# Kernel tuning notes

Measured on AMD Instinct MI355X. Metric: run time of the kernel, lower is better.

Reference implementation:

```python
import math
import jax, jax.numpy as jnp
from jax import lax
import numpy as np

D_MODEL = 2048
BATCH = 4
SEQ = 4096
DEPTH = 4

HEAD_DIM = 64
N_MIX_HEADS = D_MODEL // HEAD_DIM
A_Q_HEADS = N_MIX_HEADS // 2
A_KV_HEADS = A_Q_HEADS // 4
A_WINDOW = 128
B_Q_HEADS = N_MIX_HEADS - A_Q_HEADS
B_KV_HEADS = 2
NSA_CMP_LEN = 32
NSA_CMP_STRIDE = 16
NSA_CMP_HIDDEN = 4 * HEAD_DIM
NSA_SEL_LEN = 64
NSA_TOP_N = 16
NSA_WINDOW = 512
NSA_FORCE_SCORE = 1.0e4
C_HEADS = N_MIX_HEADS
D_FF = 4 * D_MODEL
REL_BUCKETS = 32
REL_MAX_DIST = 1024
REL_HEADS = A_Q_HEADS + B_Q_HEADS
Q_BLOCK = 128
RMS_EPS = 1e-6
ATTN_SCALE = HEAD_DIM ** -0.5
EVEN_SIZES = (A_Q_HEADS * HEAD_DIM, A_KV_HEADS * HEAD_DIM, A_KV_HEADS * HEAD_DIM, B_Q_HEADS * HEAD_DIM) + (B_KV_HEADS * HEAD_DIM,) * 6 + (3 * B_Q_HEADS,)
EVEN_IN = sum(EVEN_SIZES)
EVEN_MIX = (A_Q_HEADS + B_Q_HEADS) * HEAD_DIM
C_MIX = C_HEADS * HEAD_DIM
ODD_IN = 3 * C_MIX + C_HEADS


def rms_norm(x, g):
    xf = x.astype(jnp.float32)
    y = xf * lax.rsqrt(jnp.mean(xf * xf, axis=-1, keepdims=True) + RMS_EPS)
    return (y * g.astype(jnp.float32)).astype(x.dtype)


def rel_bucket(dist):
    n = jnp.maximum(dist, 0)
    max_exact = REL_BUCKETS // 2
    nf = jnp.maximum(n, 1).astype(jnp.float32)
    large = max_exact + (jnp.log(nf / max_exact) / math.log(REL_MAX_DIST / max_exact) * (REL_BUCKETS - max_exact)).astype(jnp.int32)
    return jnp.where(n < max_exact, n, jnp.minimum(large, REL_BUCKETS - 1))


def head_bias(tab, dist, g, r):
    b = tab[rel_bucket(dist)]
    return jnp.moveaxis(b, -1, 0).reshape(g, r, *dist.shape)


def masked_softmax(s, mask):
    s = jnp.where(mask, s.astype(jnp.float32), -jnp.inf)
    m = jnp.max(s, axis=-1, keepdims=True)
    m = jnp.where(jnp.isfinite(m), m, 0.0)
    e = jnp.exp(s - m)
    return e / jnp.maximum(jnp.sum(e, axis=-1, keepdims=True), 1e-30)


def sink_softmax(s, mask, sink):
    s = jnp.where(mask, s.astype(jnp.float32), -jnp.inf)
    m = jnp.maximum(jnp.max(s, axis=-1, keepdims=True), sink)
    e = jnp.exp(s - m)
    return e / (jnp.sum(e, axis=-1, keepdims=True) + jnp.exp(sink - m))


def swa_sink_attention(q, k, v, sinks, tab):
    B, T = q.shape[0], q.shape[1]
    G, R = A_KV_HEADS, A_Q_HEADS // A_KV_HEADS
    nb = T // Q_BLOCK
    n_prev = -(-A_WINDOW // Q_BLOCK)
    n_keys = (n_prev + 1) * Q_BLOCK

    def band(t):
        tp = jnp.pad(t, ((0, 0), (n_prev * Q_BLOCK, 0), (0, 0), (0, 0)))
        parts = [tp[:, j * Q_BLOCK:j * Q_BLOCK + T].reshape(B, nb, Q_BLOCK, G, HEAD_DIM) for j in range(n_prev + 1)]
        return jnp.concatenate(parts, axis=2)

    kb, vb = band(k), band(v)
    qb = q.reshape(B, nb, Q_BLOCK, G, R, HEAD_DIM)
    kk = jnp.arange(n_keys)
    dist = jnp.arange(Q_BLOCK)[:, None] + n_prev * Q_BLOCK - kk[None, :]
    kpos = jnp.arange(nb)[:, None] * Q_BLOCK - n_prev * Q_BLOCK + kk[None, :]
    mask = ((dist >= 0) & (dist < A_WINDOW))[None] & (kpos >= 0)[:, None, :]
    s = jnp.einsum('bnqgrd,bnkgd->bgrnqk', qb, kb) * ATTN_SCALE
    s = s.astype(jnp.float32) + head_bias(tab, dist, G, R)[:, :, None]
    p = sink_softmax(s, mask, sinks.astype(jnp.float32).reshape(G, R, 1, 1, 1))
    o = jnp.einsum('bgrnqk,bnkgd->bnqgrd', p.astype(v.dtype), vb)
    return o.reshape(B, T, A_Q_HEADS * HEAD_DIM)


def nsa_compress(kv, pe, w1, w2):
    T = kv.shape[1]
    n_cmp = (T - NSA_CMP_LEN) // NSA_CMP_STRIDE + 1
    idx = (jnp.arange(n_cmp) * NSA_CMP_STRIDE)[:, None] + jnp.arange(NSA_CMP_LEN)[None, :]
    blocks = kv[:, idx] + pe[None, None, :, None, :]
    hid = jax.nn.gelu(jnp.einsum('bnlgd,ldf->bngf', blocks, w1.reshape(NSA_CMP_LEN, HEAD_DIM, NSA_CMP_HIDDEN)))
    return jnp.einsum('bngf,fd->bngd', hid, w2)


def nsa_attention(q, k_c, v_c, k_s, v_s, k_w, v_w, gates, tab):
    B, T = q.shape[0], q.shape[1]
    G, R = B_KV_HEADS, B_Q_HEADS // B_KV_HEADS
    nb = T // Q_BLOCK
    NC = k_c.shape[1]
    NS = T // NSA_SEL_LEN
    top_n = min(NSA_TOP_N, NS)
    cstart = jnp.arange(NC) * NSA_CMP_STRIDE
    cend = cstart + NSA_CMP_LEN - 1
    sstart = jnp.arange(NS) * NSA_SEL_LEN
    overlap = ((cstart[:, None] < sstart[None, :] + NSA_SEL_LEN) & (cstart[:, None] + NSA_CMP_LEN > sstart[None, :])).astype(jnp.float32)
    tab_g = jnp.transpose(tab.reshape(REL_BUCKETS, G, R), (1, 0, 2))
    g_ids = jnp.arange(G)[None, :, None, None]
    ks_blk = jnp.transpose(k_s.reshape(B, NS, NSA_SEL_LEN, G, HEAD_DIM), (0, 3, 1, 2, 4))
    vs_blk = jnp.transpose(v_s.reshape(B, NS, NSA_SEL_LEN, G, HEAD_DIM), (0, 3, 1, 2, 4))
    kw_pad = jnp.pad(k_w, ((0, 0), (NSA_WINDOW, 0), (0, 0), (0, 0)))
    vw_pad = jnp.pad(v_w, ((0, 0), (NSA_WINDOW, 0), (0, 0), (0, 0)))
    take_blocks = jax.vmap(jax.vmap(lambda blk, ix: blk[ix]))
    q_blocks = jnp.transpose(q.reshape(B, nb, Q_BLOCK, G, R, HEAD_DIM), (1, 0, 2, 3, 4, 5))
    g_blocks = jnp.transpose(gates.reshape(B, nb, Q_BLOCK, G, R, 3), (1, 0, 2, 3, 4, 5))
    blk_ids = jnp.arange(NS)

    def one_block(args):
        i, qb, gb = args
        qpos = i * Q_BLOCK + jnp.arange(Q_BLOCK)
        dc = qpos[:, None] - cend[None, :]
        s_c = jnp.einsum('bqgrd,bcgd->bgrqc', qb, k_c) * ATTN_SCALE
        p_c = masked_softmax(s_c.astype(jnp.float32) + head_bias(tab, dc, G, R), dc >= 0)
        o_c = jnp.einsum('bgrqc,bcgd->bqgrd', p_c.astype(v_c.dtype), v_c)
        imp = jnp.einsum('bgrqc,cs->bgqs', p_c, overlap)
        cur = qpos // NSA_SEL_LEN
        forced = (blk_ids[None, :] == 0) | (blk_ids[None, :] == cur[:, None]) | (blk_ids[None, :] == cur[:, None] - 1)
        future = sstart[None, :] > qpos[:, None]
        imp = jnp.where(future, -jnp.inf, jnp.where(forced, NSA_FORCE_SCORE, imp))
        top_val, top_idx = lax.top_k(imp, top_n)
        n_sel = top_n * NSA_SEL_LEN
        ks = take_blocks(ks_blk, top_idx).reshape(B, G, Q_BLOCK, n_sel, HEAD_DIM)
        vs = take_blocks(vs_blk, top_idx).reshape(B, G, Q_BLOCK, n_sel, HEAD_DIM)
        kpos_s = (top_idx[..., None] * NSA_SEL_LEN + jnp.arange(NSA_SEL_LEN)).reshape(B, G, Q_BLOCK, n_sel)
        ds = qpos[None, None, :, None] - kpos_s
        mask_s = jnp.repeat(jnp.isfinite(top_val), NSA_SEL_LEN, axis=-1) & (ds >= 0)
        bias_s = jnp.moveaxis(tab_g[g_ids, rel_bucket(ds)], -1, 2)
        s_s = jnp.einsum('bqgrd,bgqkd->bgrqk', qb, ks) * ATTN_SCALE
        p_s = masked_softmax(s_s.astype(jnp.float32) + bias_s, mask_s[:, :, None])
        o_s = jnp.einsum('bgrqk,bgqkd->bqgrd', p_s.astype(vs.dtype), vs)
        kw = lax.dynamic_slice_in_dim(kw_pad, i * Q_BLOCK, Q_BLOCK + NSA_WINDOW, axis=1)
        vw = lax.dynamic_slice_in_dim(vw_pad, i * Q_BLOCK, Q_BLOCK + NSA_WINDOW, axis=1)
        kpos_w = i * Q_BLOCK - NSA_WINDOW + jnp.arange(Q_BLOCK + NSA_WINDOW)
        dw = qpos[:, None] - kpos_w[None, :]
        mask_w = (dw >= 0) & (dw < NSA_WINDOW) & (kpos_w >= 0)[None, :]
        s_w = jnp.einsum('bqgrd,bkgd->bgrqk', qb, kw) * ATTN_SCALE
        p_w = masked_softmax(s_w.astype(jnp.float32) + head_bias(tab, dw, G, R), mask_w)
        o_w = jnp.einsum('bgrqk,bkgd->bqgrd', p_w.astype(vw.dtype), vw)
        g = jax.nn.sigmoid(gb.astype(jnp.float32)).astype(qb.dtype)
        o = g[..., 0:1] * o_c + g[..., 1:2] * o_s + g[..., 2:3] * o_w
        return o.reshape(B, Q_BLOCK, B_Q_HEADS * HEAD_DIM)

    out = lax.map(one_block, (jnp.arange(nb), q_blocks, g_blocks))
    return jnp.transpose(out, (1, 0, 2, 3)).reshape(B, T, B_Q_HEADS * HEAD_DIM)


def forgetting_attention(q, k, v, f_logit):
    B, T, H = q.shape[0], q.shape[1], q.shape[2]
    nb = T // Q_BLOCK
    c = jnp.moveaxis(jnp.cumsum(jax.nn.log_sigmoid(f_logit.astype(jnp.float32)), axis=1), 1, 2)
    q_blocks = jnp.transpose(q.reshape(B, nb, Q_BLOCK, H, HEAD_DIM), (1, 0, 2, 3, 4))
    c_blocks = jnp.transpose(c.reshape(B, H, nb, Q_BLOCK), (2, 0, 1, 3))
    kpos = jnp.arange(T)

    def one_block(args):
        i, qb, cq = args
        qpos = i * Q_BLOCK + jnp.arange(Q_BLOCK)
        s = jnp.einsum('bqhd,bkhd->bhqk', qb, k).astype(jnp.float32) * ATTN_SCALE
        s = s + cq[..., None] - c[:, :, None, :]
        p = masked_softmax(s, kpos[None, :] <= qpos[:, None])
        return jnp.einsum('bhqk,bkhd->bqhd', p.astype(v.dtype), v)

    out = lax.map(one_block, (jnp.arange(nb), q_blocks, c_blocks))
    return jnp.transpose(out, (1, 0, 2, 3, 4)).reshape(B, T, H * HEAD_DIM)


def even_mixer(h, w_in, w_out, sinks, pe_k, pe_v, ck_w1, ck_w2, cv_w1, cv_w2, rel_bias):
    B, T = h.shape[0], h.shape[1]
    splits = [int(s) for s in np.cumsum(EVEN_SIZES)[:-1]]
    qa, ka, va, qb, kc, vc, ksl, vsl, kwn, vwn, gt = jnp.split(h @ w_in, splits, axis=-1)
    heads = lambda t, n: t.reshape(B, T, n, HEAD_DIM)
    a_out = swa_sink_attention(heads(qa, A_Q_HEADS), heads(ka, A_KV_HEADS), heads(va, A_KV_HEADS), sinks, rel_bias[:, :A_Q_HEADS])
    k_cmp = nsa_compress(heads(kc, B_KV_HEADS), pe_k, ck_w1, ck_w2)
    v_cmp = nsa_compress(heads(vc, B_KV_HEADS), pe_v, cv_w1, cv_w2)
    b_out = nsa_attention(heads(qb, B_Q_HEADS), k_cmp, v_cmp, heads(ksl, B_KV_HEADS), heads(vsl, B_KV_HEADS), heads(kwn, B_KV_HEADS), heads(vwn, B_KV_HEADS), gt, rel_bias[:, A_Q_HEADS:])
    return jnp.concatenate([a_out, b_out], axis=-1) @ w_out


def odd_mixer(h, w_in, w_out, f_bias):
    B, T = h.shape[0], h.shape[1]
    q, k, v, f = jnp.split(h @ w_in, [C_MIX, 2 * C_MIX, 3 * C_MIX], axis=-1)
    heads = lambda t: t.reshape(B, T, C_HEADS, HEAD_DIM)
    return forgetting_attention(heads(q), heads(k), heads(v), f + f_bias) @ w_out


def setup_inputs(seed: int = 0) -> dict:
    key = jax.random.key(seed)
    ks = jax.random.split(key, 20)
    ne = (DEPTH + 1) // 2
# ... rest of the reference not shown
```

## Files before the change

### kernel.hip

```cpp
#include <hip/hip_runtime.h>
#include <hip/hip_cooperative_groups.h>
#include <cstdio>
#include <cstdint>
#include <cmath>
namespace cg = cooperative_groups;
__device__ __forceinline__ int mk_ltid() { int t = threadIdx.x; asm volatile("" : "+v"(t)); return t; }
__device__ __forceinline__ int mk_bid() { int t = blockIdx.x; asm volatile("" : "+s"(t)); return t; }
__device__ __forceinline__ int mk_grid() { int t = gridDim.x; asm volatile("" : "+s"(t)); return t; }
namespace pg8 {
#define PG8_LAS __attribute__((address_space(3)))
typedef unsigned short bf16_t;
typedef short bf16x8 __attribute__((ext_vector_type(8)));
typedef float f32x4 __attribute__((ext_vector_type(4)));
typedef unsigned u32x4 __attribute__((ext_vector_type(4)));
constexpr int BM = 256, BK = 64, HALF = 128, HTB = HALF * BK * 2  , STAGE_BYTES = 8 * HTB, NXCD = 8, WGM = 8;

__host__ __device__ __forceinline__ int lds_byte(int r, int c) { const int st = (r >> 4) * 2 + (c >> 5), rr = r & 15, cc = c & 31, ob = rr * 64 + cc * 2; return st * 1024 + (ob ^ (((ob >> 9) & 1) << 5)); }
__host__ __device__ __forceinline__ void stage_rc(int b, int& R, int& C) { const int st = b / 1024, sb = b % 1024, swz = sb ^ (((sb >> 9) & 1) << 5); R = (st >> 1) * 16 + swz / 64; C = (st & 1) * 32 + (swz % 64) / 2; }
__host__ __device__ __forceinline__ int perm32(int rho) { const int n = rho >> 4, i = rho & 15; return 8 * (i >> 2) + 4 * n + (i & 3); }

struct Unit { int pm, pn; };
struct Gemm { const bf16_t* A; const bf16_t* Bt; int M, N, K; };

struct StaticOrder {
    int nM, nN, nwg, G, c;
    __host__ __device__ void init(int M, int N, int G_, int c_) { nM = M / BM; nN = N / BM; nwg = nM * nN; G = G_; c = c_; }
    __host__ __device__ bool next(int i, Unit& u) const {
        const long L = (long)i * G + c; if (L >= nwg) return false;
        int wgid = (int)L; { const int q = nwg / NXCD, r = nwg % NXCD, xcd = wgid % NXCD, off = wgid / NXCD; wgid = (xcd < r ? xcd * (q + 1) : r * (q + 1) + (xcd - r) * q) + off; }
        const int nig = WGM * nN, gid = wgid / nig, fm = gid * WGM, gsz = (nM - fm) < WGM ? (nM - fm) : WGM;
        u.pm = fm + ((wgid % nig) % gsz); u.pn = (wgid % nig) / gsz; return true;
    }
    __device__ __forceinline__ void a_ready(const Unit&) const {}
    __device__ __forceinline__ void done(const Unit&) const {}
};

__device__ __forceinline__ unsigned cvt_pk_bf16(float lo, float hi) { unsigned r; asm volatile("v_cvt_pk_bf16_f32 %0, %1, %2" : "=v"(r) : "v"(lo), "v"(hi)); return r; }
typedef float f32x2 __attribute__((ext_vector_type(2)));
template <int ACT  > struct EpiBf16 {
    static constexpr bool PERM = true, AFTER_DRAIN = false;
    bf16_t* O; int ldc;
    __device__ __forceinline__ void operator()(const f32x4 (&acc)[2][2][4][2], const Unit& u, int wr, int wc, int fr, int fq) const {
        const int row0 = u.pm * BM + wr * 64 + fr; const int col0 = u.pn * BM + wc * 32 + 8 * fq;
#pragma unroll
        for (int ai = 0; ai < 2; ++ai)
#pragma unroll
            for (int m = 0; m < 4; ++m) { bf16_t* rowp = O + (size_t)(row0 + ai * HALF + m * 16) * ldc + col0;
#pragma unroll
                for (int bj = 0; bj < 2; ++bj) { f32x4 v0 = acc[ai][bj][m][0], v1 = acc[ai][bj][m][1];
                    if (ACT == 2) {
#pragma unroll
                        for (int e = 0; e < 4; ++e) { float a = v0[e] > 0.f ? v0[e] : 0.f; v0[e] = a * a; float b = v1[e] > 0.f ? v1[e] : 0.f; v1[e] = b * b; } }
                    u32x4 w; w.x = cvt_pk_bf16(v0[0], v0[1]); w.y = cvt_pk_bf16(v0[2], v0[3]); w.z = cvt_pk_bf16(v1[0], v1[1]); w.w = cvt_pk_bf16(v1[2], v1[3]);
                    *(u32x4*)(rowp + bj * HALF) = w; } }
    }
};
struct EpiRes {
    static constexpr bool PERM = false, AFTER_DRAIN = false;
    const float* base; float* out; int ldc;
    __device__ __forceinline__ void operator()(const f32x4 (&acc)[2][2][4][2], const Unit& u, int wr, int wc, int fr, int fq) const {
        const int row0 = u.pm * BM + wr * 64 + fr; const int col0 = u.pn * BM + wc * 32 + 4 * fq;
#pragma unroll
        for (int ai = 0; ai < 2; ++ai)
#pragma unroll
            for (int m = 0; m < 4; ++m) { const size_t off = (size_t)(row0 + ai * HALF + m * 16) * ldc + col0;
#pragma unroll
                for (int bj = 0; bj < 2; ++bj)
#pragma unroll
                    for (int n = 0; n < 2; ++n) { const f32x4 b = *(const f32x4*)(base + off + bj * HALF + n * 16); *(f32x4*)(out + off + bj * HALF + n * 16) = b + acc[ai][bj][m][n]; } }
    }
};
template <class Epi, class Sched, bool ALIGN_EPI = false, bool SP2 = false>
__device__ __forceinline__ void gemm_phase(PG8_LAS unsigned char* lds, const Gemm g, const Sched& S, const Epi& E) {
    const int tid = mk_ltid(), wid = __builtin_amdgcn_readfirstlane(tid >> 6), lane = tid & 63, wr = wid >> 2, wc = wid & 3, fr = lane & 15, fq = lane >> 4;
    const int K = g.K, nt = K / BK;
    unsigned voffA[2], voffB[2];
#pragma unroll
    for (int i = 0; i < 2; ++i) { int R, C; stage_rc(tid * 16 + i * 8192, R, C); const int Rb = Epi::PERM ? ((R & ~31) + perm32(R & 31)) : R;
        voffA[i] = (unsigned)(R * K + C) * 2u; voffB[i] = (unsigned)(Rb * K + C) * 2u; }
    const size_t kstep = (size_t)(BK * 2);
    const size_t hstep = (size_t)HALF * K * 2;
    const size_t tstep = 2 * hstep;
    const unsigned ldsw = (unsigned)wid * 1024u;
    const int aoff = lds_byte(wr * 64 + fr, fq * 8), boff = lds_byte(wc * 32 + fr, fq * 8);
#define PG8_SA(b, h) (((b) * 2 + (h)) * HTB)
#define PG8_SB(b, h) ((4 + (b) * 2 + (h)) * HTB)
#define PG8_STAGE(bufoff, gbase, voff) do { _Pragma("unroll") for (int _i = 0; _i < 2; ++_i) \
        __builtin_amdgcn_global_load_lds((const unsigned*)((const char*)(gbase) + (voff)[_i]), (PG8_LAS unsigned*)(lds + (bufoff) + ldsw + _i * 8192), 16, 0, 0); } while (0)
#define PG8_LDA(dst, b, h) do { _Pragma("unroll") for (int m = 0; m < 4; ++m) _Pragma("unroll") for (int k = 0; k < 2; ++k) dst[m][k] = *(const PG8_LAS bf16x8*)(lds + PG8_SA(b, h) + aoff + m * 2048 + k * 1024); } while (0)
#define PG8_LDB(dst, b, h) do { _Pragma("unroll") for (int n = 0; n < 2; ++n) _Pragma("unroll") for (int k = 0; k < 2; ++k) dst[n][k] = *(const PG8_LAS bf16x8*)(lds + PG8_SB(b, h) + boff + n * 2048 + k * 1024); } while (0)
#define PG8_MMA(ai, bj, At, Bt) do { __builtin_amdgcn_s_setprio(1); _Pragma("unroll") for (int m = 0; m < 4; ++m) _Pragma("unroll") for (int n = 0; n < 2; ++n) _Pragma("unroll") for (int k = 0; k < 2; ++k) \
// ... 368 lines not shown
        __builtin_amdgcn_sched_barrier(0); \
        if (actc_) { if (VAR != 1) softmax_step(C0, C1, oT, m, l, sc.rowok(tc)); if (VAR != 2) pv_mma(vf_, C0, C1, oT); else { oT[0] = oT[0] + C0 * __builtin_bit_cast(v2u, vf_[3])[0]; oT[1] = oT[1] + C1 * __builtin_bit_cast(v2u, vf_[9])[1]; } } \
        if (actn_) sc.apply(N0, N1, tn, AUXL + b1_ * 64); \
        tc = tn; tn = tnn; tnn = t3_; bi = b1_; \
        if (tc < 0) break; }
    for (;;) {
        ATT_STEP(a0, a1, b0, b1)
        ATT_STEP(b0, b1, a0, a1)
    }
#undef ATT_STEP
}
struct RangeSeq { int cur, last; __device__ __forceinline__ int pop() { const int t = cur; if (t > last) return -1; cur = t + 1; return t; } };
struct MaskSeq { unsigned long long rem; __device__ __forceinline__ int pop() { if (rem == 0ull) return -1; const int t = __builtin_ctzll(rem); rem &= rem - 1ull; return t; } };

__device__ __forceinline__ void cumsum_phase(LAS unsigned char* lds, const bf16_t* QKV, const float* fb, float* CL2) {
    const int tid = mk_ltid(), lane = tid & 63, wave = tid >> 6;
    LAS float* wtot = (LAS float*)lds;
    for (int u = mk_bid(); u < NB * 32; u += mk_grid()) {
        const int b = u >> 5, h = u & 31; const float bias = fb[h];
        float v[8]; float run = 0.f;
#pragma unroll
        for (int i = 0; i < 8; ++i) { const int t = tid * 8 + i; const float x = bf2f(QKV[(size_t)(b * SEQ + t) * ODD_PAD + O_F + h]) + bias;
            const float ls = fminf(x, 0.f) - log1pf(expf(-fabsf(x))); run += ls; v[i] = run; }
        float inc = run;
#pragma unroll
        for (int o = 1; o < 64; o <<= 1) { const float t = __shfl_up(inc, o); if (lane >= o) inc += t; }
        __syncthreads();
        if (lane == 63) wtot[wave] = inc;
        __syncthreads();
        float off = inc - run;
        for (int w2 = 0; w2 < wave; ++w2) off += wtot[w2];
        float* o = CL2 + (size_t)u * SEQ + tid * 8;
#pragma unroll
        for (int i = 0; i < 8; ++i) o[i] = (v[i] + off) * LOG2E;
    }
}

struct FoxSc {
    int qw0, qpos, hi;
    __device__ __forceinline__ bool active(int t) const { return 64 * t <= qw0 + 31; }
    __device__ __forceinline__ bool rowok(int) const { return true; }
    __device__ __forceinline__ void apply(v16f& p0, v16f& p1, int t, const LAS float* aux) const {
        const LAS float* kbp = aux + 4 * hi;
        v16f c0, c1;
#pragma unroll
        for (int g = 0; g < 4; ++g) {
            const v4f x0 = *(const LAS v4f*)(kbp + 8 * g), x1 = *(const LAS v4f*)(kbp + 32 + 8 * g);
#pragma unroll
            for (int e = 0; e < 4; ++e) { c0[4 * g + e] = x0[e]; c1[4 * g + e] = x1[e]; }
        }
        p0 = p0 * C1 - c0; p1 = p1 * C1 - c1;
        if (64 * t + 63 > qw0) {
#pragma unroll
            for (int r = 0; r < 16; ++r) { const int kv = 64 * t + crow(r, hi);
                if (kv > qpos) p0[r] = -INFINITY; if (kv + 32 > qpos) p1[r] = -INFINITY; }
        }
    }
};

template <int VAR = 0>
__device__ __forceinline__ void fox_phase(LAS unsigned char* lds, const bf16_t* QKV, const float* CL2, bf16_t* AO) {
    const int w = __builtin_amdgcn_readfirstlane(mk_ltid() >> 6);
    for (int j = mk_bid(); j < NB * 32 * 16; j += mk_grid()) {
        const int tid = mk_ltid(), lane = tid & 63, r32 = lane & 31, hi = lane >> 5;
        const int rr = j >> 7, bh = j & 127, i2 = rr >> 1; int sel = rr & 1; if (i2 & 1) sel ^= 1;
        const int qb = 15 - (2 * i2 + sel), b = bh >> 5, h = bh & 31;
        const int q0 = qb * 256, qw0 = q0 + 32 * w, qpos = qw0 + r32;
        const bf16_t* Qg = QKV + (size_t)(b * SEQ + qpos) * ODD_PAD + O_Q + h * 64 + hi * 8;
        v8s qf[4];
#pragma unroll
        for (int s = 0; s < 4; ++s) qf[s] = *(const v8s*)(Qg + s * 16);
        const bf16_t* Kg = QKV + (size_t)(b * SEQ) * ODD_PAD + O_K + h * 64;
        const bf16_t* Vg = QKV + (size_t)(b * SEQ) * ODD_PAD + O_V + h * 64;
        v16f oT[2];
#pragma unroll
        for (int r = 0; r < 16; ++r) { oT[0][r] = 0.f; oT[1][r] = 0.f; }
        float m = -INFINITY, l = 0.f;
        const FoxSc sc{qw0, qpos, hi};
        attn_engine<true, VAR>(lds, Kg, Vg, ODD_PAD, CL2 + (size_t)(b * 32 + h) * SEQ, RangeSeq{0, (q0 + 256) / 64 - 1}, qf, oT, m, l, sc, tid, lane);
        l += __shfl_xor(l, 32);
        const float inv = 1.f / l;
        oT[0] = oT[0] * inv; oT[1] = oT[1] * inv;
        store_o(AO + (size_t)(b * SEQ + qpos) * DM + h * 64, oT, hi);
    }
}

__device__ __forceinline__ float gelu_tanh(float x) {
    const float u = 0.7978845608028654f * (x + 0.044715f * x * x * x);
    const float t = 1.f - 2.f / (1.f + __expf(2.f * u));
    return 0.5f * x * (1.f + t);
}
__device__ __forceinline__ void compress_unit(LAS unsigned char* lds, int u, const bf16_t* QKV, const float* pe_k, const float* pe_v,
                                              const bf16_t* CW1  , const bf16_t* CW2  , bf16_t* KCMP, bf16_t* VCMP) {
    const int tid = mk_ltid(), lane = tid & 63, w = __builtin_amdgcn_readfirstlane(tid >> 6), r32 = lane & 31, hi = lane >> 5;
    const int kv = u >> 6, b = (u >> 4) & 3, g = (u >> 3) & 1, ch = u & 7;
    const float* pe = kv ? pe_v : pe_k;
    const bf16_t* W1 = CW1 + (size_t)kv * 256 * 2048; const bf16_t* W2 = CW2 + (size_t)kv * 64 * 256;
    bf16_t* OUT = (kv ? VCMP : KCMP) + (size_t)((b * 2 + g) * 256 + ch * 32) * 64;
    const int n = ch * 32 + r32;
    const bf16_t* Ag = QKV + (size_t)(b * SEQ + 16 * n) * EVEN_PAD + (kv ? E_VC : E_KC) + g * 64 + hi * 8;
    const bf16_t* Bg = W1 + (size_t)(32 * w + r32) * 2048 + hi * 8;
    LAS bf16_t* HID = (LAS bf16_t*)lds;
    LAS float* PE = (LAS float*)(lds + 20480);
    v16f acc;
#pragma unroll
    for (int r = 0; r < 16; ++r) acc[r] = 0.f;
    __syncthreads();
    *(LAS v4f*)(PE + tid * 4) = *(const v4f*)(pe + tid * 4);
    __syncthreads();
#pragma unroll 8
    for (int st = 0; st < 128; ++st) {
        const int li = st >> 2, d0 = (st & 3) * 16;
        const v4u ar = *(const v4u*)(Ag + (size_t)li * EVEN_PAD + d0);
        const v4f pa = *(const LAS v4f*)(PE + li * 64 + d0 + hi * 8), pb = *(const LAS v4f*)(PE + li * 64 + d0 + hi * 8 + 4);
        const v8s bfr = *(const v8s*)(Bg + st * 16);
        v4u aw;
        aw.x = pkbf(__uint_as_float(ar.x << 16) + pa.x, __uint_as_float(ar.x & 0xffff0000u) + pa.y);
        aw.y = pkbf(__uint_as_float(ar.y << 16) + pa.z, __uint_as_float(ar.y & 0xffff0000u) + pa.w);
        aw.z = pkbf(__uint_as_float(ar.z << 16) + pb.x, __uint_as_float(ar.z & 0xffff0000u) + pb.y);
        aw.w = pkbf(__uint_as_float(ar.w << 16) + pb.z, __uint_as_float(ar.w & 0xffff0000u) + pb.w);
        acc = mfma32(__builtin_bit_cast(v8s, aw), bfr, acc);
    }
#pragma unroll
    for (int r = 0; r < 16; ++r) HID[crow(r, hi) * 264 + 32 * w + r32] = (bf16_t)(pkbf(gelu_tanh(acc[r]), 0.f) & 0xffffu);
    __syncthreads();
    if (w < 2) {
        v16f o;
#pragma unroll
        for (int r = 0; r < 16; ++r) o[r] = 0.f;
        const bf16_t* B2 = W2 + (size_t)(32 * w + r32) * 256 + hi * 8;
#pragma unroll
        for (int st = 0; st < 16; ++st) {
            const v8s af = *(const LAS v8s*)(HID + r32 * 264 + st * 16 + hi * 8);
            const v8s bfr = *(const v8s*)(B2 + st * 16);
            o = mfma32(af, bfr, o);
        }
#pragma unroll
        for (int r = 0; r < 16; ++r) { const int nl = crow(r, hi); const bool valid = (ch * 32 + nl) < 255;
            OUT[(size_t)nl * 64 + 32 * w + r32] = valid ? (bf16_t)(pkbf(o[r], 0.f) & 0xffffu) : (bf16_t)0; }
    }
}

template <int NEGPAD>
struct TabSc {
    const LAS float* tb;
    int qpos, hi;
    __device__ __forceinline__ void apply_tab(v16f& p0, v16f& p1, int t) const {
        const LAS float* bp = tb + (NEGPAD + qpos - 64 * t - 63 - 4 * hi);
        v16f c0, c1;
#pragma unroll
        for (int r = 0; r < 16; ++r) { c0[r] = bp[63 - ((r & 3) + 8 * (r >> 2))]; c1[r] = bp[31 - ((r & 3) + 8 * (r >> 2))]; }
        p0 = p0 * C1 + c0; p1 = p1 * C1 + c1;
    }
};
struct SwaSc : TabSc<64> {
    int qw0;
    __device__ __forceinline__ bool active(int t) const { return 64 * t + 63 >= qw0 - 127 && 64 * t <= qw0 + 31; }
    __device__ __forceinline__ bool rowok(int) const { return true; }
    __device__ __forceinline__ void apply(v16f& p0, v16f& p1, int t, const LAS float*) const { apply_tab(p0, p1, t); }
};

__device__ __forceinline__ void swa_unit(LAS unsigned char* lds, int u, const bf16_t* QKV, const float* relb, const float* sinks, bf16_t* AO) {
    const int tid = mk_ltid(), lane = tid & 63, w = __builtin_amdgcn_readfirstlane(tid >> 6), r32 = lane & 31, hi = lane >> 5;
    LAS float* TB = (LAS float*)(lds + ATT_END);
    const int qblk = u >> 4, b = (u >> 2) & 3, g = u & 3;
    const int hq = 4 * g + (w >> 1), q0 = 64 * qblk, qw0 = q0 + 32 * (w & 1), qpos = qw0 + r32;
// ... 215 lines not shown
        sum = 0u; cnt = 0u; mine = 0u;
#pragma unroll
        for (unsigned j = 0; j < 16; ++j) { const unsigned c = xb_ld(&bar[XB_XCNT(j)]); sum += c; cnt += (c > 0u) ? 1u : 0u; mine = (j == x) ? c : mine; }
        if (sum == G) break;
        __builtin_amdgcn_s_sleep(1);
        if ((++sp & 255u) == 0u) { if (xb_ld(&bar[XB_TMO])) break; if (sp > XB_SPIN_CAP) { atomicAdd(&bar[XB_TMO], 1u); break; } }
    }
    nloc = mine > 0u ? mine : 1u; nx = cnt > 0u ? cnt : 1u;
}

__device__ __forceinline__ void xcd_barrier(const XcdBarrier& b) {
    asm volatile("s_waitcnt vmcnt(0)" ::: "memory");
    __syncthreads();
    if (threadIdx.x == 0) {
        unsigned* bar = b.bar;
        __builtin_amdgcn_s_waitcnt(0);
        unsigned nloc = b.st[0], nx = b.st[1];
        if (nloc == 0u) { xcd_barrier_complete(bar, b.x, nloc, nx); b.st[0] = nloc; b.st[1] = nx; }
        const unsigned old = xb_add(&bar[XB_XSUB(b.x)], 1u);
        const unsigned gen = old / nloc;
        if (old + 1u == (gen + 1u) * nloc) {
            __builtin_amdgcn_fence(__ATOMIC_RELEASE, "agent");
            asm volatile("s_waitcnt vmcnt(0)" ::: "memory");
            const unsigned og = xb_add(&bar[XB_TOP], 1u);
            const unsigned tg = og / nx;
            if (og + 1u == (tg + 1u) * nx) xb_add(&bar[XB_TOPGEN], 1u);
            else XB_SPIN(xb_ld(&bar[XB_TOPGEN]) == tg, bar);
            __builtin_amdgcn_fence(__ATOMIC_ACQUIRE, "agent");
            xb_add(&bar[XB_XGEN(b.x)], 1u);
            asm volatile("s_waitcnt vmcnt(0)" ::: "memory");
        } else {
            XB_SPIN(xb_ld(&bar[XB_XGEN(b.x)]) == gen, bar);
            __builtin_amdgcn_fence(__ATOMIC_ACQUIRE, "agent");
            asm volatile("s_waitcnt vmcnt(0)" ::: "memory");
        }
    }
    __syncthreads();
}

__global__ void __launch_bounds__(512, 2) fwd_mega(Args a_unused) {
    extern __shared__ __attribute__((aligned(16))) unsigned char lds_raw[];
    LAS unsigned char* lds = (LAS unsigned char*)lds_raw;
    cg::grid_group grid = cg::this_grid();
    volatile LAS unsigned* xst = (volatile LAS unsigned*)(lds + LDS_BYTES - 64);
    if (threadIdx.x < 2) xst[threadIdx.x] = 0u;
    __syncthreads();
    XcdBarrier xb = xcd_barrier_post((unsigned*)arg_ws(), xst);
#define WSP(off) (arg_ws() + (off))
    prologue_phase(lds);
#ifdef DUP_PRO
    prologue_phase(lds);
#endif
    norm_phase(arg_in(0), arg_in(2), (bf16_t*)WSP(WS_XN), nullptr);
    grid.sync();
#pragma unroll 1
    for (int L = 0; L < 4; ++L) {
        const int e = L >> 1;
        if ((L & 1) == 0) {
            { pg8::Gemm gm{(const bf16_t*)WSP(WS_XN), (const bf16_t*)WSP(WS_WIE) + (size_t)e * EVEN_PAD * DM, MTOK, EVEN_PAD, DM}; pg8::StaticOrder S; S.init(MTOK, EVEN_PAD, mk_grid(), mk_bid());
              pg8::EpiBf16<0> E{(bf16_t*)WSP(WS_QKV), EVEN_PAD}; pg8::gemm_phase<pg8::EpiBf16<0>, pg8::StaticOrder, true, true>(lds, gm, S, E); }
            xcd_barrier(xb);
            evenA_phase(lds, (const bf16_t*)WSP(WS_QKV), arg_in(1), arg_in(7) + e * 16, arg_in(8) + e * 2048, arg_in(9) + e * 2048,
                        (const bf16_t*)WSP(WS_CW1) + (size_t)e * 2 * 256 * 2048, (const bf16_t*)WSP(WS_CW2) + (size_t)e * 2 * 64 * 256, (bf16_t*)WSP(WS_KCMP), (bf16_t*)WSP(WS_VCMP), (bf16_t*)WSP(WS_AO));
            xcd_barrier(xb);
#ifdef DUP_EVENA
            evenA_phase(lds, (const bf16_t*)WSP(WS_QKV), arg_in(1), arg_in(7) + e * 16, arg_in(8) + e * 2048, arg_in(9) + e * 2048,
                        (const bf16_t*)WSP(WS_CW1) + (size_t)e * 2 * 256 * 2048, (const bf16_t*)WSP(WS_CW2) + (size_t)e * 2 * 64 * 256, (bf16_t*)WSP(WS_KCMP), (bf16_t*)WSP(WS_VCMP), (bf16_t*)WSP(WS_AO));
            xcd_barrier(xb);
#endif
            nsa_phase(lds, (const bf16_t*)WSP(WS_QKV), arg_in(1), (const bf16_t*)WSP(WS_KCMP), (const bf16_t*)WSP(WS_VCMP), (bf16_t*)WSP(WS_AO), (float*)WSP(WS_XN));
            xcd_barrier(xb);
#ifdef DUP_NSA
            nsa_phase(lds, (const bf16_t*)WSP(WS_QKV), arg_in(1), (const bf16_t*)WSP(WS_KCMP), (const bf16_t*)WSP(WS_VCMP), (bf16_t*)WSP(WS_AO), (float*)WSP(WS_XN));
            xcd_barrier(xb);
#endif
            { pg8::Gemm gm{(const bf16_t*)WSP(WS_AO), (const bf16_t*)WSP(WS_WOE) + (size_t)e * DM * DM, MTOK, DM, DM}; pg8::StaticOrder S; S.init(MTOK, DM, mk_grid(), mk_bid());
              pg8::EpiRes E{(L == 0) ? arg_in(0) : (const float*)arg_out(), arg_out(), DM}; pg8::gemm_phase<pg8::EpiRes, pg8::StaticOrder, true, true>(lds, gm, S, E); }
        } else {
            { pg8::Gemm gm{(const bf16_t*)WSP(WS_XN), (const bf16_t*)WSP(WS_WIO) + (size_t)e * ODD_PAD * DM, MTOK, ODD_PAD, DM}; pg8::StaticOrder S; S.init(MTOK, ODD_PAD, mk_grid(), mk_bid());
              pg8::EpiBf16<0> E{(bf16_t*)WSP(WS_QKV), ODD_PAD}; pg8::gemm_phase<pg8::EpiBf16<0>, pg8::StaticOrder, true, true>(lds, gm, S, E); }
            xcd_barrier(xb);
            cumsum_phase(lds, (const bf16_t*)WSP(WS_QKV), arg_in(16) + e * 32, (float*)WSP(WS_C));
            xcd_barrier(xb);
            fox_phase(lds, (const bf16_t*)WSP(WS_QKV), (const float*)WSP(WS_C), (bf16_t*)WSP(WS_AO));
            xcd_barrier(xb);
#ifdef DUP_FOX
            fox_phase<DUP_FOX>(lds, (const bf16_t*)WSP(WS_QKV), (const float*)WSP(WS_C), (bf16_t*)WSP(WS_XN));
            xcd_barrier(xb);
#endif
#ifdef DUP_SYNC
            for (int i_ = 0; i_ < 20; ++i_) xcd_barrier(xb);
#endif
            { pg8::Gemm gm{(const bf16_t*)WSP(WS_AO), (const bf16_t*)WSP(WS_WOO) + (size_t)e * DM * DM, MTOK, DM, DM}; pg8::StaticOrder S; S.init(MTOK, DM, mk_grid(), mk_bid());
              pg8::EpiRes E{(const float*)arg_out(), arg_out(), DM}; pg8::gemm_phase<pg8::EpiRes, pg8::StaticOrder, true, true>(lds, gm, S, E); }
        }
        xcd_barrier(xb);
        norm_phase(arg_out(), arg_in(3) + L * DM, (bf16_t*)WSP(WS_XN), nullptr);
#ifdef DUP_NORM
        norm_phase(arg_out(), arg_in(3) + L * DM, (bf16_t*)WSP(WS_XN), nullptr);
#endif
        xcd_barrier(xb);
        { pg8::Gemm gm{(const bf16_t*)WSP(WS_XN), (const bf16_t*)WSP(WS_WUP) + (size_t)L * DFF * DM, MTOK, DFF, DM}; pg8::StaticOrder S; S.init(MTOK, DFF, mk_grid(), mk_bid());
          pg8::EpiBf16<2> E{(bf16_t*)WSP(WS_H), DFF}; pg8::gemm_phase<pg8::EpiBf16<2>, pg8::StaticOrder, true, true>(lds, gm, S, E); }
        xcd_barrier(xb);
#ifdef DUP_UP
        { pg8::Gemm gm{(const bf16_t*)WSP(WS_XN), (const bf16_t*)WSP(WS_WUP) + (size_t)L * DFF * DM, MTOK, DFF, DM}; pg8::StaticOrder S; S.init(MTOK, DFF, mk_grid(), mk_bid());
          pg8::EpiBf16<2> E{(bf16_t*)WSP(WS_H), DFF}; pg8::gemm_phase<pg8::EpiBf16<2>, pg8::StaticOrder, true, true>(lds, gm, S, E); }
        xcd_barrier(xb);
#endif
        { pg8::Gemm gm{(const bf16_t*)WSP(WS_H), (const bf16_t*)WSP(WS_WDN) + (size_t)L * DM * DFF, MTOK, DM, DFF}; pg8::StaticOrder S; S.init(MTOK, DM, mk_grid(), mk_bid());
          pg8::EpiRes E{(const float*)arg_out(), arg_out(), DM}; pg8::gemm_phase<pg8::EpiRes, pg8::StaticOrder, true, true>(lds, gm, S, E); }
        xcd_barrier(xb);
#ifdef DUP_NORM
        if (L < 3) norm_phase(arg_out(), arg_in(2) + (L + 1) * DM, (bf16_t*)WSP(WS_XN), nullptr);
#endif
        if (L < 3) { norm_phase(arg_out(), arg_in(2) + (L + 1) * DM, (bf16_t*)WSP(WS_XN), nullptr); xcd_barrier(xb); }
        else norm_phase(arg_out(), arg_in(4), nullptr, arg_out());
    }
#undef WSP
}

extern "C" void kernel_launch(void* const* d_in, const int* in_sizes, int n_in, void* d_out, int out_size, void* d_ws, size_t ws_size, hipStream_t stream) {
    static int grid = 0;
    if (grid == 0) {
        if (n_in != 19 || out_size != MTOK * DM || ws_size < WS_END) { fprintf(stderr, "kernel_launch: unexpected shapes (n_in %d out %d ws %zu)\n", n_in, out_size, ws_size); grid = -1; return; }
        int dev = 0, cus = 0, per_cu = 0;
        (void)hipGetDevice(&dev);
        (void)hipDeviceGetAttribute(&cus, hipDeviceAttributeMultiprocessorCount, dev);
        (void)hipFuncSetAttribute((const void*)fwd_mega, hipFuncAttributeMaxDynamicSharedMemorySize, LDS_BYTES);
        (void)hipOccupancyMaxActiveBlocksPerMultiprocessor(&per_cu, (const void*)fwd_mega, 512, LDS_BYTES);
        if (per_cu < 1) per_cu = 1;
        grid = cus * per_cu;
        fprintf(stderr, "kernel_launch: grid %d (cus %d x %d)\n", grid, cus, per_cu);
    }
    if (grid < 0) return;
    if (hipMemsetAsync(d_ws, 0, 16384, stream) != hipSuccess) { fprintf(stderr, "kernel_launch: memset of the barrier words failed\n"); return; }
    Args a{};
    for (int i = 0; i < 19; ++i) a.in[i] = (const float*)d_in[i];
    a.out = (float*)d_out; a.ws = (unsigned char*)d_ws;
    void* args[] = {&a};
    hipError_t e = hipLaunchCooperativeKernel((void*)fwd_mega, dim3(grid), dim3(512), args, LDS_BYTES, stream);
    if (e != hipSuccess) fprintf(stderr, "cooperative launch failed: %s (grid %d)\n", hipGetErrorString(e), grid);
}
```

Before: 8.319 ms.

## Process two query row-groups per wave in FoX attention to reuse K/V tiles

Adds a new FoX attention phase that gives each wave 64 query rows (two 32-row groups) and makes each work unit cover a 512-row query block instead of 256. Every K/V tile loaded into LDS, along with its forget-gate cumsum, now feeds two QK and PV MMA streams, which cuts LDS traffic and global K/V loads per query. K/V tiles go through a 3-deep LDS ring with register prefetch two tiles ahead. The cost is roughly double the accumulator registers, which can lower occupancy, and half as many work units, which can worsen load balance on the causal triangle.

```diff
diff --git a/kernel.hip b/kernel.hip
--- a/kernel.hip
+++ b/kernel.hip
@@ -7,6 +7,7 @@
 __device__ __forceinline__ int mk_ltid() { int t = threadIdx.x; asm volatile("" : "+v"(t)); return t; }
 __device__ __forceinline__ int mk_bid() { int t = blockIdx.x; asm volatile("" : "+s"(t)); return t; }
 __device__ __forceinline__ int mk_grid() { int t = gridDim.x; asm volatile("" : "+s"(t)); return t; }
+#define FOX2 1
 namespace pg8 {
 #define PG8_LAS __attribute__((address_space(3)))
 typedef unsigned short bf16_t;
@@ -541,6 +542,69 @@
         const float inv = 1.f / l;
         oT[0] = oT[0] * inv; oT[1] = oT[1] * inv;
         store_o(AO + (size_t)(b * SEQ + qpos) * DM + h * 64, oT, hi);
+    }
+}
+
+__device__ __forceinline__ void fox_scores(v16f& p0, v16f& p1, const v16f& c0, const v16f& c1, bool diag, int t, int qpos, int hi) {
+    p0 = p0 * C1 - c0; p1 = p1 * C1 - c1;
+    if (diag) {
+#pragma unroll
+        for (int r = 0; r < 16; ++r) { const int kv = 64 * t + crow(r, hi); if (kv > qpos) p0[r] = -INFINITY; if (kv + 32 > qpos) p1[r] = -INFINITY; }
+    }
+}
+__device__ __forceinline__ void fox2_phase(LAS unsigned char* lds, const bf16_t* QKV, const float* CL2, bf16_t* AO) {
+    const int w = __builtin_amdgcn_readfirstlane(mk_ltid() >> 6);
+    LAS float* AUXL = (LAS float*)(lds + ATT_AUX);
+    for (int j = mk_bid(); j < NB * 32 * 8; j += mk_grid()) {
+        const int tid = mk_ltid(), lane = tid & 63, r32 = lane & 31, hi = lane >> 5;
+        const int rr = j >> 7, bh = j & 127, i2 = rr >> 1; int sel = rr & 1; if (i2 & 1) sel ^= 1;
+        const int qb = 7 - (2 * i2 + sel), b = bh >> 5, h = bh & 31;
+        const int q0 = qb * 512, qw0 = q0 + 64 * w, qposA = qw0 + r32, qposB = qposA + 32;
+        const bf16_t* Qg = QKV + (size_t)(b * SEQ + qposA) * ODD_PAD + O_Q + h * 64 + hi * 8;
+        v8s qa[4], qb_[4];
+#pragma unroll
+        for (int s = 0; s < 4; ++s) { qa[s] = *(const v8s*)(Qg + s * 16); qb_[s] = *(const v8s*)(Qg + (size_t)32 * ODD_PAD + s * 16); }
+        const bf16_t* Kg = QKV + (size_t)(b * SEQ) * ODD_PAD + O_K + h * 64;
+        const bf16_t* Vg = QKV + (size_t)(b * SEQ) * ODD_PAD + O_V + h * 64;
+        const float* cl = CL2 + (size_t)(b * 32 + h) * SEQ;
+        const int nt = (q0 + 512) / 64, tw = qw0 >> 6;
+        v16f oA[2], oB[2];
+#pragma unroll
+        for (int r = 0; r < 16; ++r) { oA[0][r] = 0.f; oA[1][r] = 0.f; oB[0][r] = 0.f; oB[1][r] = 0.f; }
+        float mA = -INFINITY, lA = 0.f, mB = -INFINITY, lB = 0.f;
+        v4u kr = ld_tile(Kg, 0, ODD_PAD, tid), vr = ld_tile(Vg, 0, ODD_PAD, tid); float ar = (tid < 64) ? cl[tid] : 0.f;
+        v4u kr2 = ld_tile(Kg, 64, ODD_PAD, tid), vr2 = ld_tile(Vg, 64, ODD_PAD, tid); float ar2 = (tid < 64) ? cl[64 + tid] : 0.f;
+        __syncthreads();
+        st_k(lds + ATT_K, kr, tid); st_v(lds + ATT_V, vr, tid); if (tid < 64) AUXL[tid] = ar;
+        st_k(lds + ATT_K + KTB, kr2, tid); st_v(lds + ATT_V + VTB, vr2, tid); if (tid < 64) AUXL[64 + tid] = ar2;
+        kr = ld_tile(Kg, 128, ODD_PAD, tid); vr = ld_tile(Vg, 128, ODD_PAD, tid); if (tid < 64) ar = cl[128 + tid];
+        int bi = 0;
+#pragma unroll 1
+        for (int t = 0; t < nt; ++t) {
+            __syncthreads();
+            const int b2 = (bi >= 1) ? bi - 1 : 2;
+            if (t + 2 < nt) { st_k(lds + ATT_K + b2 * KTB, kr, tid); st_v(lds + ATT_V + b2 * VTB, vr, tid); if (tid < 64) AUXL[b2 * 64 + tid] = ar;
+                if (t + 3 < nt) { kr = ld_tile(Kg, 64 * (t + 3), ODD_PAD, tid); vr = ld_tile(Vg, 64 * (t + 3), ODD_PAD, tid); if (tid < 64) ar = cl[64 * (t + 3) + tid]; } }
+            if (t <= tw) {
+                const bool diag = (t == tw);
+                v16f a0, a1, b0, b1;
+                { v8s kf[8]; k_load(lds + ATT_K + bi * KTB, kf, r32, hi); qk_mma(kf, qa, a0, a1); qk_mma(kf, qb_, b0, b1); }
+                { v16f c0, c1; const LAS float* kbp = AUXL + bi * 64 + 4 * hi;
+#pragma unroll
+                  for (int g = 0; g < 4; ++g) { const v4f x0 = *(const LAS v4f*)(kbp + 8 * g), x1 = *(const LAS v4f*)(kbp + 32 + 8 * g);
+#pragma unroll
+                      for (int e = 0; e < 4; ++e) { c0[4 * g + e] = x0[e]; c1[4 * g + e] = x1[e]; } }
+                  fox_scores(a0, a1, c0, c1, diag, t, qposA, hi); fox_scores(b0, b1, c0, c1, diag, t, qposB, hi); }
+                softmax_step(a0, a1, oA, mA, lA, true); softmax_step(b0, b1, oB, mB, lB, true);
+                { v4s vf[16]; v_load(lds + ATT_V + bi * VTB, vf, lane); pv_mma(vf, a0, a1, oA); pv_mma(vf, b0, b1, oB); }
+            }
+            bi = (bi == 2) ? 0 : bi + 1;
+        }
+        lA += __shfl_xor(lA, 32); lB += __shfl_xor(lB, 32);
+        const float ia = 1.f / lA, ib = 1.f / lB;
+        oA[0] = oA[0] * ia; oA[1] = oA[1] * ia; oB[0] = oB[0] * ib; oB[1] = oB[1] * ib;
+        store_o(AO + (size_t)(b * SEQ + qposA) * DM + h * 64, oA, hi);
+        store_o(AO + (size_t)(b * SEQ + qposB) * DM + h * 64, oB, hi);
     }
 }
 
@@ -922,7 +986,11 @@
             xcd_barrier(xb);
             cumsum_phase(lds, (const bf16_t*)WSP(WS_QKV), arg_in(16) + e * 32, (float*)WSP(WS_C));
             xcd_barrier(xb);
+#ifdef FOX2
+            fox2_phase(lds, (const bf16_t*)WSP(WS_QKV), (const float*)WSP(WS_C), (bf16_t*)WSP(WS_AO));
+#else
             fox_phase(lds, (const bf16_t*)WSP(WS_QKV), (const float*)WSP(WS_C), (bf16_t*)WSP(WS_AO));
+#endif
             xcd_barrier(xb);
 #ifdef DUP_FOX
             fox_phase<DUP_FOX>(lds, (const bf16_t*)WSP(WS_QKV), (const float*)WSP(WS_C), (bf16_t*)WSP(WS_XN));
```

After: 8.216 ms. No clear change (-1.2%).
